# Performance work log

Measured on AMD Instinct MI355X. Metric: run time of the kernel, lower is better.

## Reference

```python
"""Hybrid post-norm decoder layer: MoBA block-sparse attention and FoX forgetting attention run in parallel.

The two branches run on the same residual-stream input and are merged with Griffin-style per-channel
sigmoid gates. Each branch has a Mamba-style SiLU gate path. A T5 relative-position bias is added to
the MoBA logits, and a DeepNorm post-LayerNorm is applied.

Input  x: (BATCH, SEQ, D_MODEL) float32
Output  : (BATCH, SEQ, D_MODEL)
"""
import math
import jax, jax.numpy as jnp
from jax import lax
import numpy as np

D_MODEL = 4096
BATCH = 4
SEQ = 4096
DEPTH = 1

HEAD_DIM = 128
MOBA_HEADS = 16
FOX_HEADS = 16
MOBA_WIDTH = MOBA_HEADS * HEAD_DIM
FOX_WIDTH = FOX_HEADS * HEAD_DIM
MOBA_BLOCK = 256
MOBA_TOPK = 3
MOBA_Q_CHUNK = 16
FOX_Q_BLOCK = 128
T5_NUM_BUCKETS = 32
T5_MAX_DISTANCE = 128
LN_EPS = 1e-5
FORGET_BIAS_INIT = 3.0
DEEPNORM_ALPHA = (2.0 * DEPTH) ** 0.25
DEEPNORM_BETA = (8.0 * DEPTH) ** -0.25
IN_SIZES = [MOBA_WIDTH] * 4 + [FOX_WIDTH] * 4 + [FOX_HEADS, 2 * D_MODEL]
IN_COLS = int(sum(IN_SIZES))
IN_SPLITS = [int(v) for v in np.cumsum(IN_SIZES)[:-1]]


def t5_bucket(dist):
    """Causal T5 bucket of a non-negative distance t - s (int32) -> [0, 32)."""
    max_exact = T5_NUM_BUCKETS // 2
    d = jnp.maximum(dist, 1).astype(jnp.float32)
    large = max_exact + (jnp.log(d / max_exact) / math.log(T5_MAX_DISTANCE / max_exact)
                         * (T5_NUM_BUCKETS - max_exact)).astype(jnp.int32)
    large = jnp.minimum(large, T5_NUM_BUCKETS - 1)
    return jnp.where(dist < max_exact, dist, large)


def moba_attention(q, k, v, rel_bias_table):
    """q,k,v: (B,H,S,Dh); rel_bias_table: (32,H). Returns (B,H,S,Dh)."""
    B, H, S, Dh = q.shape
    nb = -(-S // MOBA_BLOCK)
    pad = nb * MOBA_BLOCK - S
    kp = jnp.pad(k, ((0, 0), (0, 0), (0, pad), (0, 0)))
    vp = jnp.pad(v, ((0, 0), (0, 0), (0, pad), (0, 0)))
    kb = kp.reshape(B, H, nb, MOBA_BLOCK, Dh)
    vb = vp.reshape(B, H, nb, MOBA_BLOCK, Dh)
    k_mean = jnp.mean(kb.astype(jnp.float32), axis=3)
    bias_hb = rel_bias_table.T.astype(jnp.float32)
    scale = HEAD_DIM ** -0.5
    topk = min(MOBA_TOPK, nb)
    C = MOBA_Q_CHUNK
    n_chunks = S // C
    qc = q.reshape(B, H, n_chunks, C, Dh).transpose(2, 0, 1, 3, 4)
    b_idx = jnp.arange(B)[:, None, None, None]
    h_idx = jnp.arange(H)[None, :, None, None]
    blk_ar = jnp.arange(MOBA_BLOCK, dtype=jnp.int32)

    def chunk(args):
        ci, qi = args
        q_pos = ci * C + jnp.arange(C, dtype=jnp.int32)
        own = (ci * C) // MOBA_BLOCK
        gate = jnp.einsum("bhcd,bhnd->bhcn", qi.astype(jnp.float32), k_mean)
        past = jnp.arange(nb)[None, :] < own
        gate = jnp.where(past[None, None], gate, -1e30)
        _, sel = lax.top_k(gate, topk)
        slot_valid = jnp.arange(topk) < own
        sel = jnp.where(slot_valid, sel, 0)
        k_sel = kb[b_idx, h_idx, sel].reshape(B, H, C, topk * MOBA_BLOCK, Dh)
        v_sel = vb[b_idx, h_idx, sel].reshape(B, H, C, topk * MOBA_BLOCK, Dh)
        s_sel = jnp.einsum("bhcd,bhckd->bhck", qi, k_sel).astype(jnp.float32) * scale
        key_pos_sel = (sel[..., None] * MOBA_BLOCK + blk_ar).reshape(B, H, C, topk * MOBA_BLOCK)
        dist_sel = jnp.maximum(q_pos[:, None] - key_pos_sel, 0)
        s_sel = s_sel + bias_hb[h_idx, t5_bucket(dist_sel)]
        valid_sel = jnp.repeat(slot_valid, MOBA_BLOCK)
        s_sel = jnp.where(valid_sel, s_sel, -jnp.inf)
        k_own = lax.dynamic_index_in_dim(kb, own, axis=2, keepdims=False)
        v_own = lax.dynamic_index_in_dim(vb, own, axis=2, keepdims=False)
        s_own = jnp.einsum("bhcd,bhkd->bhck", qi, k_own).astype(jnp.float32) * scale
        dist_own = q_pos[:, None] - (own * MOBA_BLOCK + blk_ar)[None, :]
        s_own = s_own + bias_hb[:, t5_bucket(jnp.maximum(dist_own, 0))]
        s_own = jnp.where(dist_own >= 0, s_own, -jnp.inf)
        p = jax.nn.softmax(jnp.concatenate([s_sel, s_own], axis=-1), axis=-1).astype(v.dtype)
        p_sel, p_own = p[..., :topk * MOBA_BLOCK], p[..., topk * MOBA_BLOCK:]
        return (jnp.einsum("bhck,bhckd->bhcd", p_sel, v_sel)
                + jnp.einsum("bhck,bhkd->bhcd", p_own, v_own))

    out = lax.map(chunk, (jnp.arange(n_chunks, dtype=jnp.int32), qc))
    return out.transpose(1, 2, 0, 3, 4).reshape(B, H, S, Dh)


def forgetting_attention(q, k, v, log_f):
    """q,k,v: (B,H,S,Dh); log_f: (B,H,S) float32 log forget gates. Returns (B,H,S,Dh)."""
    B, H, S, Dh = q.shape
    c = jnp.cumsum(log_f, axis=-1)
    nqb = S // FOX_Q_BLOCK
    qb = q.reshape(B, H, nqb, FOX_Q_BLOCK, Dh).transpose(2, 0, 1, 3, 4)
    cb = c.reshape(B, H, nqb, FOX_Q_BLOCK).transpose(2, 0, 1, 3)
    key_pos = jnp.arange(S, dtype=jnp.int32)
    scale = HEAD_DIM ** -0.5

    def block(args):
        bi, qi, ci = args
        q_pos = bi * FOX_Q_BLOCK + jnp.arange(FOX_Q_BLOCK, dtype=jnp.int32)
        s = jnp.einsum("bhqd,bhkd->bhqk", qi, k).astype(jnp.float32) * scale
        s = s + ci[..., None] - c[:, :, None, :]
        s = jnp.where(key_pos[None, :] <= q_pos[:, None], s, -jnp.inf)
        p = jax.nn.softmax(s, axis=-1).astype(v.dtype)
        return jnp.einsum("bhqk,bhkd->bhqd", p, v)

    out = lax.map(block, (jnp.arange(nqb, dtype=jnp.int32), qb, cb))
    return out.transpose(1, 2, 0, 3, 4).reshape(B, H, S, Dh)


def layer_norm(h, gain, bias):
    hf = h.astype(jnp.float32)
    mu = jnp.mean(hf, axis=-1, keepdims=True)
    var = jnp.mean(jnp.square(hf - mu), axis=-1, keepdims=True)
    return ((hf - mu) * lax.rsqrt(var + LN_EPS) * gain + bias).astype(h.dtype)


def setup_inputs(seed: int = 0) -> dict:
    key = jax.random.key(seed)
    ks = jax.random.split(key, 10)
    x = jax.random.normal(ks[0], (BATCH, SEQ, D_MODEL), jnp.float32)
    col_scale = jnp.concatenate([
        jnp.ones((2 * MOBA_WIDTH,)), jnp.full((MOBA_WIDTH,), DEEPNORM_BETA), jnp.ones((MOBA_WIDTH,)),
        jnp.ones((2 * FOX_WIDTH,)), jnp.full((FOX_WIDTH,), DEEPNORM_BETA), jnp.ones((FOX_WIDTH,)),
        jnp.ones((FOX_HEADS + 2 * D_MODEL,))]).astype(jnp.float32)
    w_in = jax.random.normal(ks[1], (DEPTH, D_MODEL, IN_COLS), jnp.float32) * D_MODEL ** -0.5 * col_scale
    b_forget = FORGET_BIAS_INIT + 0.1 * jax.random.normal(ks[2], (DEPTH, FOX_HEADS), jnp.float32)
    b_gate = 0.1 * jax.random.normal(ks[3], (DEPTH, 2, D_MODEL), jnp.float32)
    rel_bias_table = 0.5 * jax.random.normal(ks[4], (T5_NUM_BUCKETS, MOBA_HEADS), jnp.float32)
    w_branch = (jax.random.normal(ks[5], (DEPTH, 2, MOBA_WIDTH, D_MODEL), jnp.float32)
                * MOBA_WIDTH ** -0.5 * DEEPNORM_BETA)
    w_out = jax.random.normal(ks[6], (DEPTH, D_MODEL, D_MODEL), jnp.float32) * D_MODEL ** -0.5 * DEEPNORM_BETA
    ln_gain = 1.0 + 0.1 * jax.random.normal(ks[7], (DEPTH, D_MODEL), jnp.float32)
    ln_bias = 0.1 * jax.random.normal(ks[8], (DEPTH, D_MODEL), jnp.float32)
    return {"x": x, "w_in": w_in, "b_forget": b_forget, "b_gate": b_gate,
            "rel_bias_table": rel_bias_table, "w_branch": w_branch, "w_out": w_out,
            "ln_gain": ln_gain, "ln_bias": ln_bias}


def reference(x, w_in, b_forget, b_gate, rel_bias_table, w_branch, w_out, ln_gain, ln_bias):
    B, S, D = x.shape

    def heads(t, H):
        return t.reshape(B, S, H, HEAD_DIM).transpose(0, 2, 1, 3)

    def merge_heads(t):
        return t.transpose(0, 2, 1, 3).reshape(B, S, -1)

    for layer in range(DEPTH):
        proj = jnp.einsum("bsd,de->bse", x, w_in[layer])
        qa, ka, va, za, qf, kf, vf, zf, f_logit, g_logit = jnp.split(proj, IN_SPLITS, axis=-1)
        ya = merge_heads(moba_attention(heads(qa, MOBA_HEADS), heads(ka, MOBA_HEADS),
                                        heads(va, MOBA_HEADS), rel_bias_table))
        ya = ya * jax.nn.silu(za)
        log_f = jax.nn.log_sigmoid(f_logit.astype(jnp.float32) + b_forget[layer]).transpose(0, 2, 1)
        yf = merge_heads(forgetting_attention(heads(qf, FOX_HEADS), heads(kf, FOX_HEADS),
                                              heads(vf, FOX_HEADS), log_f))
        yf = yf * jax.nn.silu(zf)
        ua = jnp.einsum("bsw,wd->bsd", ya, w_branch[layer, 0])
        uf = jnp.einsum("bsw,wd->bsd", yf, w_branch[layer, 1])
        gates = jax.nn.sigmoid(g_logit.reshape(B, S, 2, D) + b_gate[layer])
        merged = gates[:, :, 0] * ua + gates[:, :, 1] * uf
        out = jnp.einsum("bsd,de->bse", merged, w_out[layer])
        x = layer_norm(DEEPNORM_ALPHA * x + out, ln_gain[layer], ln_bias[layer])
    return x
```

## Files before the change

### kernel.hip

```cpp
#include <hip/hip_runtime.h>
#include <hip/hip_cooperative_groups.h>
#include <cstdio>
#include <cstdint>
namespace cg = cooperative_groups;

#define LAS __attribute__((address_space(3)))
typedef unsigned short bf16_t;
typedef short bf16x8 __attribute__((ext_vector_type(8)));
typedef short s16x4 __attribute__((ext_vector_type(4)));
typedef float f32x2 __attribute__((ext_vector_type(2)));
typedef float f32x4 __attribute__((ext_vector_type(4)));
typedef float f32x16 __attribute__((ext_vector_type(16)));
typedef unsigned u32x2 __attribute__((ext_vector_type(2)));
typedef unsigned u32x4 __attribute__((ext_vector_type(4)));

constexpr int SEQ = 4096, DM = 4096, NTOK = 16384, NH = 16;
constexpr int INCOLS = 24592;
constexpr int LDP = 24576;
constexpr int COL_QA = 0, COL_KA = 2048, COL_VA = 4096, COL_ZA = 6144, COL_QF = 8192, COL_KF = 10240, COL_VF = 12288, COL_ZF = 14336,
              COL_G0 = 16384, COL_G1 = 20480;
constexpr float LOG2E = 1.4426950408889634f;
constexpr float ATT_SCALE = 0.08838834764831845f;
constexpr float DN_ALPHA = 1.189207115002721f;
constexpr float LN_EPS = 1e-5f;
// ... 143 lines not shown
#undef PG8_DSR
#undef PG8_SA
#undef PG8_SB
#undef PG8_STAGE
#undef PG8_LDA
#undef PG8_LDB
#undef PG8_MMA
#undef PG8_WAIT_V
#undef PG8_WAIT_L
#undef PG8_BAR
#undef PG8_SCHED
}

__device__ __forceinline__ float clampl(float l) { return fminf(fmaxf(l, -30.f), 30.f); }
struct EpiProj {
    static constexpr bool PERM = true;
    bf16_t* hm; bf16_t* gbuf; const float* b_gate; float* ksum; int mode; float scale;
    __device__ __forceinline__ void operator()(const f32x4 (&acc)[2][2][4][2], const Unit& un, int wr, int wc, int fr, int fq) const {
        Unit u; u.pm = un.pm; u.pn = mode ? un.pn + 16 : un.pn;
        const int row0 = u.pm * BM + wr * 64 + fr;
        if (u.pn >= 8 && u.pn < 16) {
#pragma unroll
            for (int bj = 0; bj < 2; ++bj)
#pragma unroll
                for (int n = 0; n < 2; ++n) { f32x4 sm = acc[0][bj][0][n];
#pragma unroll
                    for (int m = 1; m < 4; ++m) sm += acc[0][bj][m][n];
#pragma unroll
                    for (int m = 0; m < 4; ++m) sm += acc[1][bj][m][n];
#pragma unroll
                    for (int j = 0; j < 4; ++j) { float v = sm[j]; v += __shfl_xor(v, 1); v += __shfl_xor(v, 2); v += __shfl_xor(v, 4); v += __shfl_xor(v, 8);
                        if (fr == 0) atomicAdd(ksum + ((size_t)((u.pm >> 4) * NH + (u.pn - 8) * 2 + bj) * 16 + (u.pm & 15)) * 128 + wc * 32 + 8 * fq + 4 * n + j, v); } }
        }
        const bool isg = (u.pn >= 64);
        f32x4 bv[2][2];
#pragma unroll
        for (int bj = 0; bj < 2; ++bj)
#pragma unroll
            for (int n = 0; n < 2; ++n) bv[bj][n] = isg ? *(const f32x4*)(b_gate + (u.pn - 64) * BM + wc * 32 + 8 * fq + bj * HALF + 4 * n) : (f32x4){0.f, 0.f, 0.f, 0.f};
        bf16_t* base; size_t rstride, bjstride;
        if (isg) { base = gbuf + (size_t)row0 * LDG + (u.pn - 64) * BM + wc * 32 + 8 * fq; rstride = LDG; bjstride = HALF; }
        else { const int b = u.pm >> 4, s0 = (row0 & 4095); base = hm + (size_t)(u.pn >> 3) * HM_REG + ((size_t)(b * NH + (u.pn & 7) * 2) * SEQ + s0) * 128 + wc * 32 + 8 * fq; rstride = 128; bjstride = (size_t)SEQ * 128; }
#pragma unroll
        for (int ai = 0; ai < 2; ++ai)
#pragma unroll
            for (int m = 0; m < 4; ++m) { bf16_t* rowp = base + (size_t)(ai * HALF + m * 16) * rstride;
#pragma unroll
                for (int bj = 0; bj < 2; ++bj) { f32x4 v0 = acc[ai][bj][m][0] * scale, v1 = acc[ai][bj][m][1] * scale;
                    if (isg) {
#pragma unroll
                        for (int j = 0; j < 4; ++j) { v0[j] = __builtin_amdgcn_rcpf(1.f + __builtin_amdgcn_exp2f(-LOG2E * clampl(v0[j] + bv[bj][0][j])));
                                                      v1[j] = __builtin_amdgcn_rcpf(1.f + __builtin_amdgcn_exp2f(-LOG2E * clampl(v1[j] + bv[bj][1][j]))); } }
                    u32x4 w; w.x = cvt_pk_bf16(v0[0], v0[1]); w.y = cvt_pk_bf16(v0[2], v0[3]); w.z = cvt_pk_bf16(v1[0], v1[1]); w.w = cvt_pk_bf16(v1[2], v1[3]);
                    *(u32x4*)(rowp + bj * bjstride) = w; } }
    }
};
struct EpiMerged {
    static constexpr bool PERM = true;
    bf16_t* O; const bf16_t* gb;
    __device__ __forceinline__ void mid(f32x4 (&acc)[2][2][4][2], const Unit& u, int wr, int wc, int fr, int fq) const {
        const bf16_t* gp = gb + (size_t)(u.pm * BM + wr * 64 + fr) * LDG + u.pn * BM + wc * 32 + 8 * fq;
#pragma unroll
        for (int ai = 0; ai < 2; ++ai)
#pragma unroll
            for (int m = 0; m < 4; ++m)
#pragma unroll
                for (int bj = 0; bj < 2; ++bj) { const bf16_t* p = gp + (size_t)(ai * HALF + m * 16) * LDG + bj * HALF;
                    const u32x4 a = *(const u32x4*)p, b = *(const u32x4*)(p + DM);
                    acc[ai][bj][m][0][0] *= bflo(a.x) * __builtin_amdgcn_rcpf(bflo(b.x)); acc[ai][bj][m][0][1] *= bfhi(a.x) * __builtin_amdgcn_rcpf(bfhi(b.x));
                    acc[ai][bj][m][0][2] *= bflo(a.y) * __builtin_amdgcn_rcpf(bflo(b.y)); acc[ai][bj][m][0][3] *= bfhi(a.y) * __builtin_amdgcn_rcpf(bfhi(b.y));
                    acc[ai][bj][m][1][0] *= bflo(a.z) * __builtin_amdgcn_rcpf(bflo(b.z)); acc[ai][bj][m][1][1] *= bfhi(a.z) * __builtin_amdgcn_rcpf(bfhi(b.z));
                    acc[ai][bj][m][1][2] *= bflo(a.w) * __builtin_amdgcn_rcpf(bflo(b.w)); acc[ai][bj][m][1][3] *= bfhi(a.w) * __builtin_amdgcn_rcpf(bfhi(b.w));
                    __builtin_amdgcn_sched_barrier(0); }
    }
    __device__ __forceinline__ void operator()(const f32x4 (&acc)[2][2][4][2], const Unit& u, int wr, int wc, int fr, int fq) const {
        const int row0 = u.pm * BM + wr * 64 + fr, col0 = u.pn * BM + wc * 32 + 8 * fq;
        const bf16_t* gp = gb + (size_t)row0 * LDG + DM + col0;
        constexpr float F = SC_M / (SC_Y * SC_WB);
#pragma unroll
        for (int ai = 0; ai < 2; ++ai)
#pragma unroll
            for (int m = 0; m < 4; ++m)
#pragma unroll
                for (int bj = 0; bj < 2; ++bj) { const u32x4 b = *(const u32x4*)(gp + (size_t)(ai * HALF + m * 16) * LDG + bj * HALF);
                    const f32x4 v0 = acc[ai][bj][m][0] * F, v1 = acc[ai][bj][m][1] * F;
                    u32x2 w; w.x = pk4_fp8(v0[0] * bflo(b.x), v0[1] * bfhi(b.x), v0[2] * bflo(b.y), v0[3] * bfhi(b.y));
                    w.y = pk4_fp8(v1[0] * bflo(b.z), v1[1] * bfhi(b.z), v1[2] * bflo(b.w), v1[3] * bfhi(b.w));
                    *(u32x2*)((unsigned char*)O + (size_t)(row0 + ai * HALF + m * 16) * DM + col0 + bj * HALF) = w; }
    }
};
struct EpiOut {
    static constexpr bool PERM = true;
    bf16_t* O;
    __device__ __forceinline__ void operator()(const f32x4 (&acc)[2][2][4][2], const Unit& u, int wr, int wc, int fr, int fq) const {
        const int row0 = u.pm * BM + wr * 64 + fr, col0 = u.pn * BM + wc * 32 + 8 * fq;
#pragma unroll
        for (int ai = 0; ai < 2; ++ai)
#pragma unroll
            for (int m = 0; m < 4; ++m) { bf16_t* rowp = O + (size_t)(row0 + ai * HALF + m * 16) * DM + col0;
#pragma unroll
                for (int bj = 0; bj < 2; ++bj) { constexpr float F = 1.f / (SC_M * SC_WO); const f32x4 v0 = acc[ai][bj][m][0] * F, v1 = acc[ai][bj][m][1] * F;
                    u32x4 w; w.x = cvt_pk_bf16(v0[0], v0[1]); w.y = cvt_pk_bf16(v0[2], v0[3]); w.z = cvt_pk_bf16(v1[0], v1[1]); w.w = cvt_pk_bf16(v1[2], v1[3]);
                    *(u32x4*)(rowp + bj * HALF) = w; } }
    }
};
}

struct TrDesc { const float* src; size_t ld_src; bf16_t* dst; size_t ld_dst; float f8scale; };
constexpr int TR_A = 32 * 256, TR_B = 32 * 128, TR_C = 2 * 16 * 64, TR_D = 32 * 64, TR_T = TR_A + TR_B + TR_C + TR_D;
__device__ __forceinline__ TrDesc tr_desc(const Params& P, int t) {
    TrDesc d;
    if (t < TR_A) { const int kt = t & 31, nt = t >> 5, c = nt * 64, r = c >> 11, within = c & 2047;
        d.src = P.w_in + (size_t)(kt * 128) * INCOLS + c; d.ld_src = INCOLS; d.ld_dst = DM;
        if (r >= 2) { d.dst = (bf16_t*)(P.WinT8 + (size_t)((r - 2) * 2048 + within) * DM + kt * 128); d.f8scale = SC_W1; }
        else { d.dst = P.WinT + (size_t)(r * 2048 + within) * DM + kt * 128; d.f8scale = 0.f; } }
    else if (t < TR_A + TR_B) { const int u = t - TR_A, kt = u & 31, nt = u >> 5; d.src = P.w_in + (size_t)(kt * 128) * INCOLS + 16400 + nt * 64; d.ld_src = INCOLS;
        d.dst = (bf16_t*)(P.WinT8 + (size_t)(12288 + nt * 64) * DM + kt * 128); d.ld_dst = DM; d.f8scale = SC_W1; }
    else if (t < TR_A + TR_B + TR_C) { const int u = t - TR_A - TR_B, br = u >> 10, v = u & 1023, kt = v & 15, nt = v >> 4;
        d.src = P.w_branch + (size_t)br * 2048 * DM + (size_t)(kt * 128) * DM + nt * 64; d.ld_src = DM; d.dst = (bf16_t*)((unsigned char*)P.WbrT + (size_t)(nt * 64) * DM + br * 2048 + kt * 128); d.ld_dst = DM; d.f8scale = SC_WB; }
    else { const int u = t - TR_A - TR_B - TR_C, kt = u & 31, nt = u >> 5; d.src = P.w_out + (size_t)(kt * 128) * DM + nt * 64; d.ld_src = DM; d.dst = (bf16_t*)((unsigned char*)P.WoutT + (size_t)(nt * 64) * DM + kt * 128); d.ld_dst = DM; d.f8scale = SC_WO; }
    return d;
}
__device__ void phase_prologue(const Params& P, char* lds) {
    const int tid = threadIdx.x, lane = tid & 63, wid = tid >> 6;
    for (int i = blockIdx.x * 512 + tid; i < 1024 * 128 / 4; i += gridDim.x * 512) *(f32x4*)(P.kmean + (size_t)i * 4) = (f32x4){0.f, 0.f, 0.f, 0.f};
    constexpr int PW = 8208;
    for (int k = tid; k < DM; k += 512) { const float* wp = P.w_in + (size_t)k * INCOLS + 16384;
        const f32x4 w0 = *(const f32x4*)wp, w1 = *(const f32x4*)(wp + 4), w2 = *(const f32x4*)(wp + 8), w3 = *(const f32x4*)(wp + 12);
        const float wv[16] = {w0[0], w0[1], w0[2], w0[3], w1[0], w1[1], w1[2], w1[3], w2[0], w2[1], w2[2], w2[3], w3[0], w3[1], w3[2], w3[3]};
#pragma unroll
        for (int n = 0; n < 16; ++n) *(bf16_t*)(lds + n * PW + k * 2) = (bf16_t)cvt_pk_bf16(wv[n], 0.f); }
    __syncthreads();
    f32x4* comb = (f32x4*)(lds + 16 * PW);
    { const int tb = wid & 3, kh = wid >> 2, r = lane & 15, kq = lane >> 4;
      for (int rt0 = blockIdx.x * 4; rt0 < NTOK / 16; rt0 += gridDim.x * 4) {
          const int rt = rt0 + tb; f32x4 acc = {0.f, 0.f, 0.f, 0.f};
          const float* xp = P.x + (size_t)(rt * 16 + r) * DM + kh * 2048 + kq * 8; bf16_t* xo = P.xb + (size_t)(rt * 16 + r) * DM + kh * 2048 + kq * 8; unsigned char* x8o = P.x8 + (size_t)(rt * 16 + r) * DM + kh * 2048 + kq * 8;
          const char* wl = lds + r * PW + (kh * 2048 + kq * 8) * 2;
#pragma unroll 4
          for (int ks = 0; ks < 64; ++ks) { const f32x4 a0 = *(const f32x4*)(xp + ks * 32), a1 = *(const f32x4*)(xp + ks * 32 + 4);
              u32x4 w = {cvt_pk_bf16(a0[0], a0[1]), cvt_pk_bf16(a0[2], a0[3]), cvt_pk_bf16(a1[0], a1[1]), cvt_pk_bf16(a1[2], a1[3])};
              *(u32x4*)(xo + ks * 32) = w;
              { u32x2 w8 = {pk4_fp8(a0[0], a0[1], a0[2], a0[3]), pk4_fp8(a1[0], a1[1], a1[2], a1[3])}; *(u32x2*)(x8o + ks * 32) = w8; }
              const bf16x8 bfr = *(const bf16x8*)(wl + ks * 64);
              acc = __builtin_amdgcn_mfma_f32_16x16x32_bf16(*reinterpret_cast<bf16x8*>(&w), bfr, acc, 0, 0, 0); }
          if (kh == 1) comb[tb * 64 + lane] = acc;
          __syncthreads();
          if (kh == 0) { acc += comb[tb * 64 + lane]; const int s0 = rt * 16, bb = s0 >> 12, sl = s0 & 4095;
              *(f32x4*)(P.flogT + (size_t)(bb * NH + r) * SEQ + sl + kq * 4) = acc; }
          __syncthreads();
      } }
    constexpr int PB = 264;
    const int nq = tid & 15, kb = tid >> 4;
#define TR_LOAD(R, tt) do { if ((tt) < TR_T) { const TrDesc dl_ = tr_desc(P, (tt)); const float* sp = dl_.src + (size_t)(kb * 4) * dl_.ld_src + nq * 4; \
        R##0 = *(const f32x4*)sp; R##1 = *(const f32x4*)(sp + dl_.ld_src); R##2 = *(const f32x4*)(sp + 2 * dl_.ld_src); R##3 = *(const f32x4*)(sp + 3 * dl_.ld_src); } } while (0)
#define TR_BODY(R, tt, lb) do { const TrDesc d = tr_desc(P, (tt)); const bool f8 = d.f8scale != 0.f; char* lb_ = (lb);                  \
        if (!f8) { _Pragma("unroll") for (int i = 0; i < 4; ++i) { u32x2 w; w.x = cvt_pk_bf16(R##0[i], R##1[i]); w.y = cvt_pk_bf16(R##2[i], R##3[i]); *(u32x2*)(lb_ + (nq * 4 + i) * PB + kb * 8) = w; } } \
        else { const float sc = d.f8scale; _Pragma("unroll") for (int i = 0; i < 4; ++i) *(unsigned*)(lb_ + (nq * 4 + i) * 144 + kb * 4) = pk4_fp8(R##0[i] * sc, R##1[i] * sc, R##2[i] * sc, R##3[i] * sc); } \
        __syncthreads();                                                                                                                  \
        TR_LOAD(R, (tt) + 2 * G);                                                                                                         \
        if (!f8) { _Pragma("unroll") for (int i = 0; i < 2; ++i) { const int id = tid + i * 512, n = id >> 4, c = id & 15;                 \
                const u32x2 a = *(const u32x2*)(lb_ + n * PB + c * 16), b2 = *(const u32x2*)(lb_ + n * PB + c * 16 + 8);                   \
                u32x4 w = {a.x, a.y, b2.x, b2.y}; *(u32x4*)(d.dst + (size_t)n * d.ld_dst + c * 8) = w; } }                                \
        else { const int n = tid >> 3, c = tid & 7; *(u32x4*)((unsigned char*)d.dst + (size_t)n * d.ld_dst + c * 16) = *(const u32x4*)(lb_ + n * 144 + c * 16); } } while (0)
    const int G = (int)gridDim.x; int t = blockIdx.x;
    f32x4 ra0, ra1, ra2, ra3, rb0, rb1, rb2, rb3;
    TR_LOAD(ra, t); TR_LOAD(rb, t + G);
    while (t < TR_T) {
        TR_BODY(ra, t, lds); t += G; if (t >= TR_T) break;
        TR_BODY(rb, t, lds + 17408); t += G;
    }
#undef TR_LOAD
#undef TR_BODY
}

__device__ void phase_stats(const Params& P, char* lds) {
    const int tid = threadIdx.x;
    float* red = (float*)lds;
    for (int id = blockIdx.x; id < 1024; id += gridDim.x) {
        const int n = id & 15, h = (id >> 4) & 15, b = id >> 8;
        const int rg = tid >> 4, ch = tid & 15;
        float a[8] = {0, 0, 0, 0, 0, 0, 0, 0};
#pragma unroll
        for (int i = 0; i < 8; ++i) { const u32x4 w = *(const u32x4*)(P.hm + 1 * HM_REG + ((size_t)(b * NH + h) * SEQ + n * 256 + rg + 32 * i) * 128 + ch * 8);
            a[0] += bflo(w.x); a[1] += bfhi(w.x); a[2] += bflo(w.y); a[3] += bfhi(w.y); a[4] += bflo(w.z); a[5] += bfhi(w.z); a[6] += bflo(w.w); a[7] += bfhi(w.w); }
#pragma unroll
        for (int j = 0; j < 8; ++j) red[rg * 128 + ch * 8 + j] = a[j];
        __syncthreads();
        if (tid < 128) { float sm = 0.f; for (int r = 0; r < 32; ++r) sm += red[r * 128 + tid]; P.kmean[(size_t)id * 128 + tid] = sm * (1.f / 256.f); }
        __syncthreads();
    }
}

constexpr int SHM_K = 16384, SHM_V = 16384;
#define KSWZ(row, colB) ((row) * 256 + ((colB) ^ (((row) & 7) << 4)))
#define SBAR() __builtin_amdgcn_sched_barrier(0)
__device__ __forceinline__ int v_st(int k, int c) { const int kk = (k & ~0xC) | ((k & 4) << 1) | ((k & 8) >> 1); return ((kk >> 3) * 4 + (c >> 5)) * 512 + ((kk & 7) * 32 + (c & 31)) * 2; }
__device__ __forceinline__ int v_rd_base(int lane) { return ((lane & 3) << 3) | (((lane >> 2) & 3) << 6) | (((lane >> 4) & 1) << 5) | (((lane >> 5) & 1) << 8); }
constexpr int v_rd_off(int d0, int ks, int half) { return d0 * 512 + ks * 4096 + half * 2048; }
__device__ __forceinline__ int crow(int r, int hi) { return (r & 3) + 8 * (r >> 2) + 4 * hi; }

template <int KB>
__device__ __forceinline__ void qkt(f32x16& p0, f32x16& p1, const char* K_lds, int r32, int hi, const bf16x8* qr) {
    const char* kb[4];
#pragma unroll
    for (int dd = 0; dd < 4; ++dd) kb[dd] = K_lds + KB * SHM_K + KSWZ(r32, (dd * 16 + hi * 8) * 2);
#pragma unroll
    for (int d0 = 0; d0 < 8; ++d0) { const char* a = kb[d0 & 3] + (d0 >> 2) * 128;
        bf16x8 b0 = *reinterpret_cast<const bf16x8*>(a);
        bf16x8 b1 = *reinterpret_cast<const bf16x8*>(a + 32 * 256);
        p0 = __builtin_amdgcn_mfma_f32_32x32x16_bf16(b0, qr[d0], p0, 0, 0, 0);
        p1 = __builtin_amdgcn_mfma_f32_32x32x16_bf16(b1, qr[d0], p1, 0, 0, 0); }
}
template <int VB>
__device__ __forceinline__ void pv_tile(f32x16* o, int vb0, bf16x8 pa0, bf16x8 pa1, bf16x8 pa2, bf16x8 pa3) {
#define TRRD(dst, off) asm volatile("ds_read_b64_tr_b16 %0, %1 offset:%2" : "=&v"(dst) : "v"(vb0), "i"(off) : "memory")
#define PV_D0(d0) do { s16x4 l0, l1, l2, l3, h0, h1, h2, h3; constexpr int b_ = VB * SHM_V + v_rd_off(d0, 0, 0); \
        TRRD(l0, b_); TRRD(h0, b_ + 2048); TRRD(l1, b_ + 4096); TRRD(h1, b_ + 6144); TRRD(l2, b_ + 8192); TRRD(h2, b_ + 10240); TRRD(l3, b_ + 12288); TRRD(h3, b_ + 14336); \
        asm volatile("s_waitcnt lgkmcnt(0)" ::: "memory"); SBAR(); \
        o[d0] = __builtin_amdgcn_mfma_f32_32x32x16_bf16(pa0, (bf16x8){l0[0], l0[1], l0[2], l0[3], h0[0], h0[1], h0[2], h0[3]}, o[d0], 0, 0, 0);   \
        o[d0] = __builtin_amdgcn_mfma_f32_32x32x16_bf16(pa1, (bf16x8){l1[0], l1[1], l1[2], l1[3], h1[0], h1[1], h1[2], h1[3]}, o[d0], 0, 0, 0);   \
        o[d0] = __builtin_amdgcn_mfma_f32_32x32x16_bf16(pa2, (bf16x8){l2[0], l2[1], l2[2], l2[3], h2[0], h2[1], h2[2], h2[3]}, o[d0], 0, 0, 0);   \
        o[d0] = __builtin_amdgcn_mfma_f32_32x32x16_bf16(pa3, (bf16x8){l3[0], l3[1], l3[2], l3[3], h3[0], h3[1], h3[2], h3[3]}, o[d0], 0, 0, 0); } while (0)
    PV_D0(0); PV_D0(1); PV_D0(2); PV_D0(3);
#undef PV_D0
#undef TRRD
}
typedef __bf16 bf16x2_t __attribute__((ext_vector_type(2)));
__device__ __forceinline__ unsigned pk2(float lo, float hi) { f32x2 v = {lo, hi}; bf16x2_t b = __builtin_convertvector(v, bf16x2_t); return *reinterpret_cast<unsigned*>(&b); }
__device__ __forceinline__ void softmax_tile(f32x16& p0, f32x16& p1, float tc, float& m_reg, float& l_reg, float& alpha, bf16x8& pa0, bf16x8& pa1, bf16x8& pa2, bf16x8& pa3) {
    float pmax = p0[0];
#pragma unroll
    for (int r = 1; r < 16; ++r) pmax = fmaxf(pmax, p0[r]);
#pragma unroll
    for (int r = 0; r < 16; ++r) pmax = fmaxf(pmax, p1[r]);
    { auto rr = __builtin_amdgcn_permlane32_swap(__float_as_uint(pmax), __float_as_uint(pmax), false, false);
      pmax = fmaxf(__uint_as_float(rr[0]), __uint_as_float(rr[1])); }
    constexpr float C2s = LOG2E * ATT_SCALE;
    const float smax = fmaf(pmax, C2s, tc);
    const bool keep = __all(smax - m_reg <= 11.5f);
    const float mn = keep ? m_reg : fmaxf(m_reg, smax);
    alpha = __builtin_amdgcn_exp2f(m_reg - mn); m_reg = mn;
    const float mnl = tc - mn;
#pragma unroll
    for (int r = 0; r < 16; ++r) p0[r] = __builtin_amdgcn_exp2f(fmaf(p0[r], C2s, mnl));
#pragma unroll
    for (int r = 0; r < 16; ++r) p1[r] = __builtin_amdgcn_exp2f(fmaf(p1[r], C2s, mnl));
    float ps = 0;
#pragma unroll
    for (int r = 0; r < 16; ++r) ps += p0[r];
#pragma unroll
    for (int r = 0; r < 16; ++r) ps += p1[r];
    { auto rr = __builtin_amdgcn_permlane32_swap(__float_as_uint(ps), __float_as_uint(ps), false, false);
      ps = __uint_as_float(rr[0]) + __uint_as_float(rr[1]); }
    l_reg = l_reg * alpha + ps;
#define PK4(P, B_, OUT) do { unsigned a0 = pk2(P[B_+0], P[B_+1]), a1 = pk2(P[B_+2], P[B_+3]);                          \
        unsigned b0 = pk2(P[B_+4], P[B_+5]), b1 = pk2(P[B_+6], P[B_+7]);                                             \
        auto r0 = __builtin_amdgcn_permlane32_swap(a0, b0, false, false); auto r1 = __builtin_amdgcn_permlane32_swap(a1, b1, false, false); \
        u32x4 w = {r0[0], r1[0], r0[1], r1[1]}; OUT = *reinterpret_cast<bf16x8*>(&w); } while (0)
    PK4(p0, 0, pa0); PK4(p0, 8, pa1); PK4(p1, 0, pa2); PK4(p1, 8, pa3);
#undef PK4
}
__device__ __forceinline__ int t5_bucket(int d) {
    if (d < 16) return d;
    const float v = logf((float)d * (1.f / 16.f)) / 2.0794415416798357f * 16.f;
    const int l = 16 + (int)v; return l < 31 ? l : 31;
}

template <int TYPE>
__device__ __forceinline__ void attn_block(const Params& P, char* lds, int b, int h, int qb) {
    int tid_ = threadIdx.x; asm volatile("" : "+v"(tid_));
    const int tid = tid_, wid = __builtin_amdgcn_readfirstlane(tid >> 6), lane = tid & 63, r32 = lane & 31, hi = lane >> 5;
    const size_t tok0 = (size_t)b * SEQ, hs0 = (size_t)(b * NH + h) * SEQ * 128;
    const bf16_t* Qp = P.hm + (TYPE * 4 + 0) * HM_REG + hs0 + (size_t)qb * 256 * 128;
    const bf16_t* Kp = P.hm + (TYPE * 4 + 1) * HM_REG + hs0;
    const bf16_t* Vp = P.hm + (TYPE * 4 + 2) * HM_REG + hs0;
    const bf16_t* Zp = P.hm + (TYPE * 4 + 3) * HM_REG + hs0 + (size_t)qb * 256 * 128;
    unsigned char* Yp = (unsigned char*)P.Y + (tok0 + qb * 256) * DM + TYPE * 2048 + h * 128;
    char* V_lds = lds; char* K_lds = lds + 3 * SHM_V;
    float* ws = (float*)(lds + 98304) + wid * 64; float* li_l = ws; float* al_l = ws + 32;
    float* cbuf = (float*)(lds + 98304 + 2048); float* relb = cbuf + 4096;
    const int NT = (qb + 1) * 4;
    const int qlo = qb * 256 + wid * 32, qpos = qlo + r32;
    constexpr float C2 = LOG2E * ATT_SCALE;
    const float NEG = -__builtin_inff();

    bf16x8 qr[8];
#pragma unroll
    for (int d0 = 0; d0 < 8; ++d0) qr[d0] = *(const bf16x8*)(Qp + (size_t)(wid * 32 + r32) * 128 + d0 * 16 + hi * 8);

    unsigned sel = 0; float b31 = 0.f;
    if constexpr (TYPE == 0) {
        if (tid < 128) cbuf[tid] = P.rel_bias[t5_bucket(tid) * NH + h] * (1.f / ATT_SCALE);
        { const int row = tid >> 4, ch = tid & 15, n = row & 15;
          const float* km = P.kmean + ((size_t)((b * NH + h) * 16 + n)) * 128 + ch * 8;
          const f32x4 a = *(const f32x4*)km, c = *(const f32x4*)(km + 4);
          float v[8] = {a[0], a[1], a[2], a[3], c[0], c[1], c[2], c[3]};
          if (row >= 16) {
#pragma unroll
              for (int j = 0; j < 8; ++j) { const float hf = __uint_as_float(cvt_pk_bf16(v[j], 0.f) << 16); v[j] = v[j] - hf; } }
          u32x4 w = {cvt_pk_bf16(v[0], v[1]), cvt_pk_bf16(v[2], v[3]), cvt_pk_bf16(v[4], v[5]), cvt_pk_bf16(v[6], v[7])};
          *(u32x4*)(K_lds + KSWZ(row, ch * 16)) = w; }
        __syncthreads();
        f32x16 g = f32x16{};
        { const char* kb[4];
#pragma unroll
          for (int dd = 0; dd < 4; ++dd) kb[dd] = K_lds + KSWZ(r32, (dd * 16 + hi * 8) * 2);
#pragma unroll
          for (int d0 = 0; d0 < 8; ++d0) { const bf16x8 a = *reinterpret_cast<const bf16x8*>(kb[d0 & 3] + (d0 >> 2) * 128);
              g = __builtin_amdgcn_mfma_f32_32x32x16_bf16(a, qr[d0], g, 0, 0, 0); } }
        float ga[16];
#pragma unroll
        for (int r = 0; r < 8; ++r) { const float mine = g[r] + g[r + 8]; const float oth = __shfl_xor(mine, 32);
            const int nb = (r & 3) + 8 * (r >> 2); ga[nb] = hi ? oth : mine; ga[nb + 4] = hi ? mine : oth; }
#pragma unroll
        for (int pass = 0; pass < 3; ++pass) { float best = NEG; int bi = -1;
#pragma unroll
            for (int n = 0; n < 16; ++n) { const bool ok = (n < qb) && !((sel >> n) & 1u) && (ga[n] > best); best = ok ? ga[n] : best; bi = ok ? n : bi; }
            if (bi >= 0) sel |= 1u << bi; }
        b31 = cbuf[127];
        __syncthreads();
    } else {
        const float* fl = P.flogT + (size_t)(b * NH + h) * SEQ; const float bfg = P.b_forget[h];
        float* sred = (float*)(lds + 98304 + 2048 + 32768);
        const bool in = tid * 8 < (qb + 1) * 256;
        float v[8]; float run = 0.f;
        if (in) { const f32x4 a = *(const f32x4*)(fl + tid * 8), c = *(const f32x4*)(fl + tid * 8 + 4);
            const float zz[8] = {a[0], a[1], a[2], a[3], c[0], c[1], c[2], c[3]};
#pragma unroll
            for (int i = 0; i < 8; ++i) { const float z = zz[i] + bfg; run += fminf(z, 0.f) - log1pf(expf(-fabsf(z))); v[i] = run; } }
        float inc = run;
#pragma unroll
        for (int off = 1; off < 64; off <<= 1) { const float ov = __shfl_up(inc, off); if (lane >= off) inc += ov; }
        if (lane == 63) sred[wid] = inc;
        __syncthreads();
        float base = inc - run;
        for (int w = 0; w < wid; ++w) base += sred[w];
        if (in) { *(f32x4*)(cbuf + tid * 8) = (f32x4){-(base + v[0]), -(base + v[1]), -(base + v[2]), -(base + v[3])};
                  *(f32x4*)(cbuf + tid * 8 + 4) = (f32x4){-(base + v[4]), -(base + v[5]), -(base + v[6]), -(base + v[7])}; }
        __syncthreads();
        constexpr float RS = 1.f / ATT_SCALE;
        if (in) { const float ref = cbuf[(tid * 8) & ~63];
            const f32x4 a = *(const f32x4*)(cbuf + tid * 8), c = *(const f32x4*)(cbuf + tid * 8 + 4);
            *(f32x4*)(relb + tid * 8) = (a - ref) * RS; *(f32x4*)(relb + tid * 8 + 4) = (c - ref) * RS; }
    }

    float m_reg = -1e30f, l_reg = 0.f; f32x16 o[4] = {};
    const int sr = tid >> 4, sc = (tid & 15) * 8, vst0 = v_st(sr, sc), vst1 = v_st(32 + sr, sc), kws = KSWZ(sr, sc * 2);
    const int vb0 = (int)(uintptr_t)V_lds + v_rd_base(lane);
    LAS unsigned char* ldsa = (LAS unsigned char*)(unsigned)(uintptr_t)lds;
    const int dk_row = wid * 4 + (lane >> 4), dk_col = ((((lane & 15) * 16) ^ ((dk_row & 7) << 4)) >> 1);
    const bf16_t* kg0 = Kp + (size_t)dk_row * 128 + dk_col;
    const int kkv = (wid >> 1) * 8 + ((lane & 31) >> 2), dv_k = (kkv & ~0xC) | ((kkv & 4) << 1) | ((kkv & 8) >> 1), dv_c = ((wid & 1) * 2 + (lane >> 5)) * 32 + (lane & 3) * 8;
    const bf16_t* vg0 = Vp + (size_t)dv_k * 128 + dv_c;
#define DMAK(k0, bf) do { _Pragma("unroll") for (int _i = 0; _i < 2; ++_i) __builtin_amdgcn_global_load_lds((const unsigned*)(kg0 + (size_t)((k0) + _i * 32) * 128), \
        (LAS unsigned*)(ldsa + 3 * SHM_V + (bf) * SHM_K + _i * 8192 + wid * 1024), 16, 0, 0); } while (0)
#define DMAV(k0, bf) do { _Pragma("unroll") for (int _i = 0; _i < 2; ++_i) __builtin_amdgcn_global_load_lds((const unsigned*)(vg0 + (size_t)((k0) + _i * 32) * 128), \
        (LAS unsigned*)(ldsa + (bf) * SHM_V + _i * 8192 + wid * 1024), 16, 0, 0); } while (0)
#define VMW() asm volatile("s_waitcnt vmcnt(0)" ::: "memory")
#define SGB(mask, n) __builtin_amdgcn_sched_group_barrier(mask, n, 0)
#define INITP(P0, P1, kq_, GEN) do {                                                                                                     \
        if constexpr (TYPE == 1) { const f32x4* cb = (const f32x4*)(relb + (kq_) + 4 * hi);                                               \
            _Pragma("unroll") for (int q = 0; q < 4; ++q) { const f32x4 c0 = cb[2 * q], c1 = cb[2 * q + 8];                               \
                _Pragma("unroll") for (int i = 0; i < 4; ++i) { P0[4 * q + i] = c0[i]; P1[4 * q + i] = c1[i]; } }                         \
        } else { P0 = f32x16{}; P1 = f32x16{}; } } while (0)
#define ADDB(P0, P1, kq_, GEN) do {                                                                                                      \
        if constexpr (TYPE == 1) {                                                                                                        \
        } else { const int nblk = (kq_) >> 8; const bool okl = (nblk == qb) || ((sel >> nblk) & 1u);                                     \
            if (GEN && ((kq_) + 191 > qlo)) {                                                                                             \
                _Pragma("unroll") for (int r = 0; r < 16; ++r) { const int d = qpos - (kq_) - crow(r, hi);                                \
                    const float t0 = cbuf[min(max(d, 0), 127)], t1 = cbuf[min(max(d - 32, 0), 127)];                                      \
                    P0[r] = (okl && d >= 0) ? P0[r] + t0 : NEG; P1[r] = (okl && d >= 32) ? P1[r] + t1 : NEG; }                            \
            } else { const float bl = okl ? b31 : NEG;                                                                                    \
                _Pragma("unroll") for (int r = 0; r < 16; ++r) { P0[r] += bl; P1[r] += bl; } } } } while (0)
#define STEP(t, PC0, PC1, PN0, PN1, INT) do { const int kb_ = (t) * 64; const bool moreK = INT || ((t) + 3 < NT), moreV = INT || ((t) + 2 < NT);  \
        const int i1 = (i0 == 2) ? 0 : i0 + 1, i2 = (i1 == 2) ? 0 : i1 + 1;                                                               \
        if (moreK) DMAK(kb_ + 192, i0); if (moreV) DMAV(kb_ + 128, i2);                                                                   \
        SBAR();                                                                                                                           \
        if (INT || (((t) + 1 < NT) && (kb_ + 64 <= qlo + 31))) { INITP(PN0, PN1, kb_ + 64, !(INT)); qkt<0>(PN0, PN1, K_lds + i1 * SHM_K, r32, hi, qr); } \
        if (INT || (kb_ <= qlo + 31)) {                                                                                                   \
            if constexpr (TYPE == 1) { if (!INT && (kb_ + 63 > qlo)) {                                                                    \
                    _Pragma("unroll") for (int r = 0; r < 16; ++r) { const int key = kb_ + crow(r, hi);                                   \
                        if (key > qpos) PC0[r] = NEG; if (key + 32 > qpos) PC1[r] = NEG; } } }                                            \
            ADDB(PC0, PC1, kb_, !(INT));                                                                                                  \
            float alpha; bf16x8 pa0, pa1, pa2, pa3;                                                                                       \
            const float tc_ = TYPE ? cbuf[kb_] * LOG2E : 0.f;                                                                             \
            softmax_tile(PC0, PC1, tc_, m_reg, l_reg, alpha, pa0, pa1, pa2, pa3);                                                              \
            \
            SBAR();                                                                                                                       \
            if (__any(alpha < 1.f)) { if (hi == 0) al_l[r32] = alpha; asm volatile("s_waitcnt lgkmcnt(0)" ::: "memory");                  \
                _Pragma("unroll") for (int d_ = 0; d_ < 4; ++d_) _Pragma("unroll") for (int r = 0; r < 16; ++r) o[d_][r] *= al_l[crow(r, hi)]; } \
            SBAR(); pv_tile<0>(o, vb0 + i0 * SHM_V, pa0, pa1, pa2, pa3);                                                                  \
        }                                                                                                                                 \
        if (moreK) asm volatile("s_waitcnt vmcnt(4) lgkmcnt(0)" ::: "memory"); else asm volatile("s_waitcnt vmcnt(0) lgkmcnt(0)" ::: "memory"); \
        __builtin_amdgcn_s_barrier(); asm volatile("" ::: "memory"); i0 = i1; } while (0)

    DMAK(0, 0); DMAV(0, 0); DMAK(64, 1); DMAK(128, 2); DMAV(64, 1);
    asm volatile("s_waitcnt vmcnt(4) lgkmcnt(0)" ::: "memory");
    __builtin_amdgcn_s_barrier(); asm volatile("" ::: "memory");
    f32x16 pA0, pA1, pB0, pB1; int i0 = 0;
    INITP(pA0, pA1, 0, true); qkt<0>(pA0, pA1, K_lds, r32, hi, qr);
    const int NI = TYPE ? 4 * qb : (qb > 0 ? 4 * qb - 4 : 0);
    int j = 0;
    for (; j < NI; j += 2) { STEP(j, pA0, pA1, pB0, pB1, 1); STEP(j + 1, pB0, pB1, pA0, pA1, 1); }
    for (; j < NT; j += 2) { STEP(j, pA0, pA1, pB0, pB1, 0); STEP(j + 1, pB0, pB1, pA0, pA1, 0); }
#undef SGB
#undef INITP
#undef ADDB
#undef STEP
#undef DMAK
#undef DMAV
#undef VMW
#undef ROWP
    if (hi == 0) li_l[r32] = l_reg;
    asm volatile("s_waitcnt lgkmcnt(0)" ::: "memory");
#pragma unroll
    for (int r = 0; r < 16; ++r) { const int orow = wid * 32 + crow(r, hi); const float rl = __builtin_amdgcn_rcpf(li_l[crow(r, hi)]);
#pragma unroll
        for (int d0 = 0; d0 < 4; ++d0) { const float z = bf2f(Zp[(size_t)orow * 128 + d0 * 32 + r32]);
            const float v = o[d0][r] * rl * z * __builtin_amdgcn_rcpf(1.f + __builtin_amdgcn_exp2f(-LOG2E * z));
            const float vn = __shfl_xor(v, 1);
            const int pk = __builtin_amdgcn_cvt_pk_fp8_f32(v * SC_Y, vn * SC_Y, 0, false);
            const int pq = __shfl_xor(pk, 2);
            if ((r32 & 3) == 0) *(unsigned*)(Yp + (size_t)orow * DM + d0 * 32 + r32) = ((unsigned)pk & 0xffffu) | ((unsigned)pq << 16); } }
    __syncthreads();
}
__device__ void phase_attention(const Params& P, char* lds) {
    const int c = blockIdx.x, xcd = c & 7, s = c >> 3;
    const int nslot = (int)(gridDim.x >> 3);
    for (int i2 = 0; ; ++i2) {
        const int slot = s + (i2 >> 1) * nslot;
        if (slot >= 128) break;
        const int x = slot & 7, gidx = slot >> 3;
        const int type = gidx >> 3, bh = (gidx & 7) * 8 + xcd;
        const int b = bh >> 4, h = bh & 15, qb = (i2 & 1) ? x : 15 - x;
        if (type == 0) attn_block<0>(P, lds, b, h, qb);
        else           attn_block<1>(P, lds, b, h, qb);
    }
}

__device__ void phase_ln(const Params& P) {
    const int lane = threadIdx.x & 63, gw = blockIdx.x * 8 + (threadIdx.x >> 6), nw = gridDim.x * 8;
    for (int row = gw; row < NTOK; row += nw) {
        const float* xp = P.x + (size_t)row * DM; const bf16_t* op = P.outb + (size_t)row * DM; float* rp = P.out + (size_t)row * DM;
        f32x4 v[16]; float s = 0.f;
#pragma unroll
        for (int i = 0; i < 8; ++i) { const int c = (i * 64 + lane) * 8;
            const f32x4 x0 = *(const f32x4*)(xp + c), x1 = *(const f32x4*)(xp + c + 4); const u32x4 ob = *(const u32x4*)(op + c);
            v[2 * i] = x0 * DN_ALPHA + (f32x4){bflo(ob.x), bfhi(ob.x), bflo(ob.y), bfhi(ob.y)};
            v[2 * i + 1] = x1 * DN_ALPHA + (f32x4){bflo(ob.z), bfhi(ob.z), bflo(ob.w), bfhi(ob.w)};
            s += (v[2 * i][0] + v[2 * i][1]) + (v[2 * i][2] + v[2 * i][3]) + (v[2 * i + 1][0] + v[2 * i + 1][1]) + (v[2 * i + 1][2] + v[2 * i + 1][3]); }
#pragma unroll
        for (int off = 32; off > 0; off >>= 1) s += __shfl_xor(s, off);
        const float mu = s * (1.f / DM); float q = 0.f;
#pragma unroll
        for (int i = 0; i < 16; ++i) { const f32x4 d = v[i] - mu; q += (d[0] * d[0] + d[1] * d[1]) + (d[2] * d[2] + d[3] * d[3]); }
#pragma unroll
        for (int off = 32; off > 0; off >>= 1) q += __shfl_xor(q, off);
        const float rs = rsqrtf(q * (1.f / DM) + LN_EPS);
#pragma unroll
        for (int i = 0; i < 16; ++i) { const int c = ((i >> 1) * 64 + lane) * 8 + (i & 1) * 4; const f32x4 gn = *(const f32x4*)(P.ln_gain + c), bs = *(const f32x4*)(P.ln_bias + c);
            *(f32x4*)(rp + c) = (v[i] - mu) * rs * gn + bs; }
    }
}

#ifndef PHASE_MASK
#define PHASE_MASK 0x7f
#endif
__global__ void __launch_bounds__(512) fwd_megakernel(Params P) {
    extern __shared__ __attribute__((aligned(16))) unsigned char shm[];
    cg::grid_group grid = cg::this_grid();
    if (PHASE_MASK & 1) phase_prologue(P, (char*)shm);
    grid.sync();
    if (PHASE_MASK & 2) {
      { pg8::StaticOrder S; S.init(NTOK, 4096, (int)gridDim.x, (int)blockIdx.x);
        pg8::Gemm g{P.xb, P.WinT, NTOK, 4096, DM}; pg8::EpiProj E{P.hm, P.gbuf, P.b_gate, P.kmean, 0, 1.f};
        pg8::gemm_phase<pg8::EpiProj, false, false>((LAS unsigned char*)shm, g, S, E); }
      { pg8::StaticOrder S; S.init(NTOK, 20480, (int)gridDim.x, (int)blockIdx.x);
        pg8::Gemm g{(const bf16_t*)P.x8, (const bf16_t*)P.WinT8, NTOK, 20480, DM / 2}; pg8::EpiProj E{P.hm, P.gbuf, P.b_gate, P.kmean, 1, 1.f / SC_W1};
        pg8::gemm_phase<pg8::EpiProj, false, true>((LAS unsigned char*)shm, g, S, E); } }
    grid.sync();
    if (PHASE_MASK & 8) phase_attention(P, (char*)shm);
    grid.sync();
    if (PHASE_MASK & 16) { pg8::StaticOrder S; S.init(NTOK, DM, (int)gridDim.x, (int)blockIdx.x);
      pg8::Gemm g{P.Y, P.WbrT, NTOK, DM, DM / 2}; pg8::EpiMerged E{P.merged, P.gbuf};
      pg8::gemm_phase<pg8::EpiMerged, true, true>((LAS unsigned char*)shm, g, S, E); }
    grid.sync();
    if (PHASE_MASK & 32) { pg8::StaticOrder S; S.init(NTOK, DM, (int)gridDim.x, (int)blockIdx.x);
      pg8::Gemm g{P.merged, P.WoutT, NTOK, DM, DM / 2}; pg8::EpiOut E{P.outb};
      pg8::gemm_phase<pg8::EpiOut, false, true>((LAS unsigned char*)shm, g, S, E); }
    grid.sync();
    if (PHASE_MASK & 64) phase_ln(P);
}

extern "C" void kernel_launch(void* const* d_in, const int* in_sizes, int n_in, void* d_out, int out_size, void* d_ws, size_t ws_size, hipStream_t stream) {
    (void)in_sizes; (void)n_in; (void)out_size;
    static int grid_blocks = 0;
    if (!grid_blocks) {
        hipError_t e = hipFuncSetAttribute((const void*)fwd_megakernel, hipFuncAttributeMaxDynamicSharedMemorySize, LDS_BYTES);
        if (e != hipSuccess) fprintf(stderr, "hipFuncSetAttribute failed: %s\n", hipGetErrorString(e));
        int dev = 0, cus = 0, per_cu = 0;
        hipGetDevice(&dev);
        hipDeviceGetAttribute(&cus, hipDeviceAttributeMultiprocessorCount, dev);
        hipOccupancyMaxActiveBlocksPerMultiprocessor(&per_cu, fwd_megakernel, 512, LDS_BYTES);
        if (per_cu < 1) per_cu = 1;
        grid_blocks = cus;
        if (grid_blocks & 7) grid_blocks &= ~7;
    }
    Params p{};
    p.x = (const float*)d_in[0]; p.w_in = (const float*)d_in[1]; p.b_forget = (const float*)d_in[2]; p.b_gate = (const float*)d_in[3];
    p.rel_bias = (const float*)d_in[4]; p.w_branch = (const float*)d_in[5]; p.w_out = (const float*)d_in[6]; p.ln_gain = (const float*)d_in[7]; p.ln_bias = (const float*)d_in[8];
    p.out = (float*)d_out;
    char* w = (char*)d_ws; size_t off = 0;
    auto take = [&](size_t bytes) { char* r = w + off; off += (bytes + 255) & ~(size_t)255; return r; };
    p.xb = (bf16_t*)take((size_t)NTOK * DM * 2);
    p.merged = (bf16_t*)take((size_t)NTOK * DM * 2);
    p.outb = p.xb;
    p.x8 = (unsigned char*)p.merged + (size_t)NTOK * DM;
    p.WinT = (bf16_t*)take((size_t)LDP * DM * 2);
    p.WinT8 = (unsigned char*)p.WinT + (size_t)4096 * DM * 2;
    p.Y = (bf16_t*)take((size_t)NTOK * DM * 2);
    p.WbrT = (bf16_t*)take((size_t)DM * DM * 2);
    p.WoutT = (bf16_t*)take((size_t)DM * DM * 2);
    p.hm = (bf16_t*)take((size_t)8 * HM_REG * 2);
    p.gbuf = (bf16_t*)take((size_t)NTOK * LDG * 2);
    p.kmean = (float*)take((size_t)1024 * 128 * 4);
    p.flogT = (float*)take((size_t)64 * SEQ * 4);
    if (off > ws_size) { fprintf(stderr, "workspace too small: need %zu have %zu\n", off, ws_size); return; }
    void* args[] = {&p};
    hipError_t e = hipLaunchCooperativeKernel((const void*)fwd_megakernel, dim3(grid_blocks), dim3(512), args, LDS_BYTES, stream);
    if (e != hipSuccess) fprintf(stderr, "cooperative launch failed: %s (grid %d)\n", hipGetErrorString(e), grid_blocks);
}
```

Before: 3.723 ms.

## Seed FoX running max from diagonal score and skip negligible key tiles

For the forgetting-attention path, each row's running max is seeded from its own diagonal logit (q·k_self plus bias and cumulative decay) before the key loop. This lets softmax_tile return early when every row's tile max is more than 151 log2 units below the running max, so the rescale and PV MFMA for that tile are skipped. Separately, the transpose phase is simplified from a two-register-set, double-buffered-LDS pipeline to a single buffer with one prefetch. The tile skip drops only contributions that underflow to zero in fp32, but the seeded max departs from the true row max, and the simpler transpose loses some overlap.

```diff
diff --git a/kernel.hip b/kernel.hip
--- a/kernel.hip
+++ b/kernel.hip
@@ -319,26 +319,33 @@
       } }
     constexpr int PB = 264;
     const int nq = tid & 15, kb = tid >> 4;
-#define TR_LOAD(R, tt) do { if ((tt) < TR_T) { const TrDesc dl_ = tr_desc(P, (tt)); const float* sp = dl_.src + (size_t)(kb * 4) * dl_.ld_src + nq * 4; \
-        R##0 = *(const f32x4*)sp; R##1 = *(const f32x4*)(sp + dl_.ld_src); R##2 = *(const f32x4*)(sp + 2 * dl_.ld_src); R##3 = *(const f32x4*)(sp + 3 * dl_.ld_src); } } while (0)
-#define TR_BODY(R, tt, lb) do { const TrDesc d = tr_desc(P, (tt)); const bool f8 = d.f8scale != 0.f; char* lb_ = (lb);                  \
-        if (!f8) { _Pragma("unroll") for (int i = 0; i < 4; ++i) { u32x2 w; w.x = cvt_pk_bf16(R##0[i], R##1[i]); w.y = cvt_pk_bf16(R##2[i], R##3[i]); *(u32x2*)(lb_ + (nq * 4 + i) * PB + kb * 8) = w; } } \
-        else { const float sc = d.f8scale; _Pragma("unroll") for (int i = 0; i < 4; ++i) *(unsigned*)(lb_ + (nq * 4 + i) * 144 + kb * 4) = pk4_fp8(R##0[i] * sc, R##1[i] * sc, R##2[i] * sc, R##3[i] * sc); } \
-        __syncthreads();                                                                                                                  \
-        TR_LOAD(R, (tt) + 2 * G);                                                                                                         \
-        if (!f8) { _Pragma("unroll") for (int i = 0; i < 2; ++i) { const int id = tid + i * 512, n = id >> 4, c = id & 15;                 \
-                const u32x2 a = *(const u32x2*)(lb_ + n * PB + c * 16), b2 = *(const u32x2*)(lb_ + n * PB + c * 16 + 8);                   \
-                u32x4 w = {a.x, a.y, b2.x, b2.y}; *(u32x4*)(d.dst + (size_t)n * d.ld_dst + c * 8) = w; } }                                \
-        else { const int n = tid >> 3, c = tid & 7; *(u32x4*)((unsigned char*)d.dst + (size_t)n * d.ld_dst + c * 16) = *(const u32x4*)(lb_ + n * 144 + c * 16); } } while (0)
-    const int G = (int)gridDim.x; int t = blockIdx.x;
-    f32x4 ra0, ra1, ra2, ra3, rb0, rb1, rb2, rb3;
-    TR_LOAD(ra, t); TR_LOAD(rb, t + G);
+    int t = blockIdx.x; f32x4 r0, r1, r2, r3;
+    if (t < TR_T) { const TrDesc d = tr_desc(P, t); const float* sp = d.src + (size_t)(kb * 4) * d.ld_src + nq * 4;
+        r0 = *(const f32x4*)sp; r1 = *(const f32x4*)(sp + d.ld_src); r2 = *(const f32x4*)(sp + 2 * d.ld_src); r3 = *(const f32x4*)(sp + 3 * d.ld_src); }
     while (t < TR_T) {
-        TR_BODY(ra, t, lds); t += G; if (t >= TR_T) break;
-        TR_BODY(rb, t, lds + 17408); t += G;
-    }
-#undef TR_LOAD
-#undef TR_BODY
+        const TrDesc d = tr_desc(P, t);
+        const bool f8 = d.f8scale != 0.f;
+        if (!f8) {
+#pragma unroll
+            for (int i = 0; i < 4; ++i) { u32x2 w; w.x = cvt_pk_bf16(r0[i], r1[i]); w.y = cvt_pk_bf16(r2[i], r3[i]); *(u32x2*)(lds + (nq * 4 + i) * PB + kb * 8) = w; }
+        } else { const float sc = d.f8scale;
+#pragma unroll
+            for (int i = 0; i < 4; ++i) *(unsigned*)(lds + (nq * 4 + i) * 144 + kb * 4) = pk4_fp8(r0[i] * sc, r1[i] * sc, r2[i] * sc, r3[i] * sc);
+        }
+        __syncthreads();
+        const int tn = t + (int)gridDim.x;
+        if (tn < TR_T) { const TrDesc dn = tr_desc(P, tn); const float* sp = dn.src + (size_t)(kb * 4) * dn.ld_src + nq * 4;
+            r0 = *(const f32x4*)sp; r1 = *(const f32x4*)(sp + dn.ld_src); r2 = *(const f32x4*)(sp + 2 * dn.ld_src); r3 = *(const f32x4*)(sp + 3 * dn.ld_src); }
+        if (!f8) {
+#pragma unroll
+            for (int i = 0; i < 2; ++i) { const int id = tid + i * 512, n = id >> 4, c = id & 15;
+                const u32x2 a = *(const u32x2*)(lds + n * PB + c * 16), b2 = *(const u32x2*)(lds + n * PB + c * 16 + 8);
+                u32x4 w = {a.x, a.y, b2.x, b2.y}; *(u32x4*)(d.dst + (size_t)n * d.ld_dst + c * 8) = w; }
+        } else { const int n = tid >> 3, c = tid & 7;
+            *(u32x4*)((unsigned char*)d.dst + (size_t)n * d.ld_dst + c * 16) = *(const u32x4*)(lds + n * 144 + c * 16); }
+        __syncthreads();
+        t = tn;
+    }
 }
 
 __device__ void phase_stats(const Params& P, char* lds) {
@@ -395,7 +402,8 @@
 }
 typedef __bf16 bf16x2_t __attribute__((ext_vector_type(2)));
 __device__ __forceinline__ unsigned pk2(float lo, float hi) { f32x2 v = {lo, hi}; bf16x2_t b = __builtin_convertvector(v, bf16x2_t); return *reinterpret_cast<unsigned*>(&b); }
-__device__ __forceinline__ void softmax_tile(f32x16& p0, f32x16& p1, float tc, float& m_reg, float& l_reg, float& alpha, bf16x8& pa0, bf16x8& pa1, bf16x8& pa2, bf16x8& pa3) {
+template <bool SK>
+__device__ __forceinline__ bool softmax_tile(f32x16& p0, f32x16& p1, float tc, float& m_reg, float& l_reg, float& alpha, bf16x8& pa0, bf16x8& pa1, bf16x8& pa2, bf16x8& pa3) {
     float pmax = p0[0];
 #pragma unroll
     for (int r = 1; r < 16; ++r) pmax = fmaxf(pmax, p0[r]);
@@ -405,6 +413,7 @@
       pmax = fmaxf(__uint_as_float(rr[0]), __uint_as_float(rr[1])); }
     constexpr float C2s = LOG2E * ATT_SCALE;
     const float smax = fmaf(pmax, C2s, tc);
+    if (SK && __all(smax - m_reg < -151.f)) { alpha = 1.f; return false; }
     const bool keep = __all(smax - m_reg <= 11.5f);
     const float mn = keep ? m_reg : fmaxf(m_reg, smax);
     alpha = __builtin_amdgcn_exp2f(m_reg - mn); m_reg = mn;
@@ -427,6 +436,7 @@
         u32x4 w = {r0[0], r1[0], r0[1], r1[1]}; OUT = *reinterpret_cast<bf16x8*>(&w); } while (0)
     PK4(p0, 0, pa0); PK4(p0, 8, pa1); PK4(p1, 0, pa2); PK4(p1, 8, pa3);
 #undef PK4
+    return true;
 }
 __device__ __forceinline__ int t5_bucket(int d) {
     if (d < 16) return d;
@@ -552,12 +562,12 @@
             ADDB(PC0, PC1, kb_, !(INT));                                                                                                  \
             float alpha; bf16x8 pa0, pa1, pa2, pa3;                                                                                       \
             const float tc_ = TYPE ? cbuf[kb_] * LOG2E : 0.f;                                                                             \
-            softmax_tile(PC0, PC1, tc_, m_reg, l_reg, alpha, pa0, pa1, pa2, pa3);                                                              \
-            \
+            const bool live_ = softmax_tile<TYPE == 1>(PC0, PC1, tc_, m_reg, l_reg, alpha, pa0, pa1, pa2, pa3);                           \
             SBAR();                                                                                                                       \
+            if (live_) {                                                                                                                  \
             if (__any(alpha < 1.f)) { if (hi == 0) al_l[r32] = alpha; asm volatile("s_waitcnt lgkmcnt(0)" ::: "memory");                  \
                 _Pragma("unroll") for (int d_ = 0; d_ < 4; ++d_) _Pragma("unroll") for (int r = 0; r < 16; ++r) o[d_][r] *= al_l[crow(r, hi)]; } \
-            SBAR(); pv_tile<0>(o, vb0 + i0 * SHM_V, pa0, pa1, pa2, pa3);                                                                  \
+            SBAR(); pv_tile<0>(o, vb0 + i0 * SHM_V, pa0, pa1, pa2, pa3); }                                                                \
         }                                                                                                                                 \
         if (moreK) asm volatile("s_waitcnt vmcnt(4) lgkmcnt(0)" ::: "memory"); else asm volatile("s_waitcnt vmcnt(0) lgkmcnt(0)" ::: "memory"); \
         __builtin_amdgcn_s_barrier(); asm volatile("" ::: "memory"); i0 = i1; } while (0)
@@ -565,6 +575,15 @@
     DMAK(0, 0); DMAV(0, 0); DMAK(64, 1); DMAK(128, 2); DMAV(64, 1);
     asm volatile("s_waitcnt vmcnt(4) lgkmcnt(0)" ::: "memory");
     __builtin_amdgcn_s_barrier(); asm volatile("" ::: "memory");
+    if constexpr (TYPE == 1) {
+        const bf16_t* kr = Kp + (size_t)(qb * 256 + wid * 32 + r32) * 128 + hi * 8; float ds = 0.f;
+#pragma unroll
+        for (int d0 = 0; d0 < 8; ++d0) { const bf16x8 kv = *(const bf16x8*)(kr + d0 * 16);
+#pragma unroll
+            for (int jj = 0; jj < 8; ++jj) ds += bf2f((bf16_t)qr[d0][jj]) * bf2f((bf16_t)kv[jj]); }
+        ds += __shfl_xor(ds, 32);
+        m_reg = fmaf(ds + relb[qpos], C2, cbuf[qpos & ~63] * LOG2E);
+    }
     f32x16 pA0, pA1, pB0, pB1; int i0 = 0;
     INITP(pA0, pA1, 0, true); qkt<0>(pA0, pA1, K_lds, r32, hi, qr);
     const int NI = TYPE ? 4 * qb : (qb > 0 ? 4 * qb - 4 : 0);
```

New measurement: 3.629 ms. 1.03x faster.
